# Performance work log

Hardware: AMD Instinct MI355X
Metric: run time of the kernel (lower is better)

## Reference

```python
import jax, jax.numpy as jnp
from jax import lax

D_MODEL = 1024
BATCH = 8
SEQ = 2048
DEPTH = 1
DEC_BATCH = 128
DEC_SEQ = 8

M_HEADS = 4
M_HEAD_DIM = D_MODEL // M_HEADS
M_WIDTH = M_HEADS * M_HEAD_DIM
CONV_W = 4
G_HEADS = 4
G_DK = D_MODEL // (2 * G_HEADS)
G_DV = D_MODEL // G_HEADS
G_KW = G_HEADS * G_DK
G_VW = G_HEADS * G_DV
G_RANK = 16
G_TAU = 16.0
D_FF = 2816
CHUNK = 64
EPS = 1e-6


IN_SPLITS = (M_WIDTH, M_WIDTH, M_WIDTH, 2 * M_HEADS, G_KW, G_KW, G_VW, G_VW, G_RANK, D_MODEL, D_MODEL)
IN_WIDTH = 3 * M_WIDTH + 2 * M_HEADS + 2 * G_KW + 2 * G_VW + G_RANK + 2 * D_MODEL


def _rmsnorm(x, g):
    xf = x.astype(jnp.float32)
    y = xf * lax.rsqrt(jnp.mean(xf * xf, axis=-1, keepdims=True) + EPS)
    return (y * g.astype(jnp.float32)).astype(x.dtype)


def _head_norm(h, g, dtype):
    y = h * lax.rsqrt(jnp.mean(h * h, axis=-1, keepdims=True) + EPS)
    B, H, T, d = h.shape
    y = y.transpose(0, 2, 1, 3).reshape(B, T, H * d)
    return (y * g.astype(jnp.float32)).astype(dtype)


def _swiglu(h, w_up, w_down):
    a, g = jnp.split(h @ w_up, 2, axis=-1)
    return (jax.nn.silu(g) * a) @ w_down


def _causal_conv(u, buf, w, b):
    full = jnp.concatenate([buf.astype(u.dtype), u], axis=1)
    T = u.shape[1]
    y = b
    for j in range(CONV_W):
        y = y + full[:, j:j + T] * w[j]
    return y, full[:, full.shape[1] - (CONV_W - 1):]


def _chunk_len(T):
    return CHUNK if T % CHUNK == 0 else T


def _to_chunks(a, L):
    B, H, T = a.shape[:3]
    a = a.reshape(B, H, T // L, L, *a.shape[3:])
    return jnp.moveaxis(a, 2, 0)


def _mlstm_scan(q, k, v, ig, lf, C0, n0, m0):
    B, H, T, d = q.shape
    L = _chunk_len(T)
    xs = tuple(_to_chunks(a, L) for a in (q, k, v, ig, lf))
    causal = jnp.tril(jnp.ones((L, L), dtype=bool))

    def step(carry, inp):
        C, n, m = carry
        qb, kb, vb, ib, fb = inp
        b = jnp.cumsum(fb, axis=-1)
        m_t = b + jnp.maximum(m[..., None], lax.cummax(ib - b, axis=2))
        inter = jnp.exp(b + m[..., None] - m_t)
        logD = b[..., :, None] - b[..., None, :] + ib[..., None, :] - m_t[..., :, None]
        Dm = jnp.exp(jnp.where(causal, logD, -jnp.inf))
        s = jnp.einsum('bhtd,bhsd->bhts', qb, kb) * Dm
        num = inter[..., None] * jnp.einsum('bhtd,bhed->bhte', qb, C) + jnp.einsum('bhts,bhse->bhte', s, vb)
        den = inter * jnp.einsum('bhtd,bhd->bht', qb, n) + jnp.sum(s, axis=-1)
        h = num / jnp.maximum(jnp.abs(den), jnp.exp(-m_t))[..., None]
        m_L = m_t[..., -1]
        w = jnp.exp(b[..., -1:] - b + ib - m_L[..., None])
        decay = jnp.exp(b[..., -1] + m - m_L)
        C_new = decay[..., None, None] * C + jnp.einsum('bhs,bhse,bhsd->bhed', w, vb, kb)
        n_new = decay[..., None] * n + jnp.einsum('bhs,bhsd->bhd', w, kb)
        return (C_new, n_new, m_L), h

    (C, n, m), hc = lax.scan(step, (C0, n0, m0), xs)
    h = jnp.moveaxis(hc, 0, 2).reshape(B, H, T, d)
    return h, C, n, m


def _gla_scan(q, k, v, la, S0):
    B, H, T, _ = q.shape
    dv = v.shape[-1]
    L = _chunk_len(T)
    xs = tuple(_to_chunks(a, L) for a in (q, k, v, la))
    causal = jnp.tril(jnp.ones((L, L), dtype=bool))[:, :, None]

    def step(S, inp):
        qb, kb, vb, ab = inp
        A = jnp.cumsum(ab, axis=2)
        inter = jnp.einsum('bhtd,bhde->bhte', qb * jnp.exp(A), S)
        diff = jnp.where(causal, A[:, :, :, None, :] - A[:, :, None, :, :], -jnp.inf)
        att = jnp.einsum('bhtd,bhtsd,bhsd->bhts', qb, jnp.exp(diff), kb)
        o = inter + jnp.einsum('bhts,bhse->bhte', att, vb)
        A_L = A[:, :, -1]
        S_new = jnp.exp(A_L)[..., None] * S + jnp.einsum('bhsd,bhse->bhde', kb * jnp.exp(A_L[:, :, None] - A), vb)
        return S_new, o

    S, oc = lax.scan(step, S0, xs)
    o = jnp.moveaxis(oc, 0, 2).reshape(B, H, T, dv)
    return o, S


def _mixer(h, conv_buf, C0, n0, m0, S0, W, l):
    B, T, _ = h.shape
    dt = h.dtype
    f32 = jnp.float32
    proj = h @ W['w_in'][l]
    idx, acc = [], 0
    for wdt in IN_SPLITS[:-1]:
        acc += wdt
        idx.append(acc)
    u_m, v_m, o_m, if_m, q_g, k_g, v_g, r_g, a_g, g_a, g_b = jnp.split(proj, idx, axis=-1)

    c, conv_new = _causal_conv(u_m, conv_buf, W['conv_w'][l], W['conv_b'][l])
    ch = jax.nn.silu(c).reshape(B, T, M_HEADS, M_HEAD_DIM)
    q = jnp.einsum('bthd,hde->bhte', ch, W['w_mq'][l]).astype(f32)
    k = (jnp.einsum('bthd,hde->bhte', ch, W['w_mk'][l]) * (M_HEAD_DIM ** -0.5)).astype(f32)
    v = v_m.reshape(B, T, M_HEADS, M_HEAD_DIM).transpose(0, 2, 1, 3).astype(f32)
    gates = (if_m.reshape(B, T, 2, M_HEADS) + W['b_if'][l]).astype(f32)
    ig = gates[:, :, 0].transpose(0, 2, 1)
    lf = jax.nn.log_sigmoid(gates[:, :, 1]).transpose(0, 2, 1)
    hm, C, n, m = _mlstm_scan(q, k, v, ig, lf, C0.astype(f32), n0.astype(f32), m0.astype(f32))
    hm = jax.nn.sigmoid(o_m) * _head_norm(hm, W['g_mhead'][l], dt)

    qg = (q_g.reshape(B, T, G_HEADS, G_DK).transpose(0, 2, 1, 3) * (G_DK ** -0.5)).astype(f32)
    kg = k_g.reshape(B, T, G_HEADS, G_DK).transpose(0, 2, 1, 3).astype(f32)
    vg = v_g.reshape(B, T, G_HEADS, G_DV).transpose(0, 2, 1, 3).astype(f32)
    la = jax.nn.log_sigmoid((a_g @ W['w_a2'][l] + W['b_a'][l]).astype(f32)) / G_TAU
    la = la.reshape(B, T, G_HEADS, G_DK).transpose(0, 2, 1, 3)
    og, S = _gla_scan(qg, kg, vg, la, S0.astype(f32))
    og = jax.nn.silu(r_g) * _head_norm(og, W['g_ghead'][l], dt)

    y = jax.nn.sigmoid(g_a) * (hm @ W['w_pa'][l]) + jax.nn.sigmoid(g_b) * (og @ W['w_pb'][l])
    out = y @ W['w_o'][l]
    return out, conv_new.astype(dt), C.astype(dt), n.astype(dt), m.astype(dt), S.astype(dt)


def _trunk(x, st_conv, st_C, st_n, st_m, st_S, W):
    convs, Cs, ns, ms, Ss = [], [], [], [], []
    for l in range(DEPTH):
        x = x + 0.5 * _swiglu(_rmsnorm(x, W['g_ffn1'][l]), W['w_ffn1_up'][l], W['w_ffn1_down'][l])
        mix, cv, C, n, m, S = _mixer(_rmsnorm(x, W['g_mix'][l]), st_conv[l], st_C[l], st_n[l], st_m[l], st_S[l], W, l)
        x = x + mix
        x = x + 0.5 * _swiglu(_rmsnorm(x, W['g_ffn2'][l]), W['w_ffn2_up'][l], W['w_ffn2_down'][l])
        convs.append(cv); Cs.append(C); ns.append(n); ms.append(m); Ss.append(S)
    y = _rmsnorm(x, W['g_final'])
    return y, jnp.stack(convs), jnp.stack(Cs), jnp.stack(ns), jnp.stack(ms), jnp.stack(Ss)


def setup_inputs(seed: int = 0) -> dict:
    key = jax.random.key(seed)
    ks = iter(jax.random.split(key, 40))
    nrm = lambda shape, s: jax.random.normal(next(ks), shape, jnp.float32) * s
    gain = lambda shape: 1.0 + nrm(shape, 0.05)
    f_bias = jnp.linspace(3.0, 6.0, M_HEADS, dtype=jnp.float32)
    b_if = jnp.stack([nrm((DEPTH, M_HEADS), 0.1), f_bias + nrm((DEPTH, M_HEADS), 0.1)], axis=1)
    return {
        "x_prompt": nrm((BATCH, SEQ, D_MODEL), 1.0),
        "x_sample": nrm((DEC_BATCH, DEC_SEQ, D_MODEL), 1.0),
        "state_conv": nrm((DEPTH, DEC_BATCH, CONV_W - 1, M_WIDTH), 1.0),
        "state_mlstm_C": nrm((DEPTH, DEC_BATCH, M_HEADS, M_HEAD_DIM, M_HEAD_DIM), 0.1),
        "state_mlstm_n": nrm((DEPTH, DEC_BATCH, M_HEADS, M_HEAD_DIM), 0.1),
        "state_mlstm_m": nrm((DEPTH, DEC_BATCH, M_HEADS), 1.0),
        "state_gla_S": nrm((DEPTH, DEC_BATCH, G_HEADS, G_DK, G_DV), 0.1),
        "g_ffn1": gain((DEPTH, D_MODEL)),
        "w_ffn1_up": nrm((DEPTH, D_MODEL, 2 * D_FF), D_MODEL ** -0.5),
        "w_ffn1_down": nrm((DEPTH, D_FF, D_MODEL), D_FF ** -0.5),
        "g_mix": gain((DEPTH, D_MODEL)),
        "w_in": nrm((DEPTH, D_MODEL, IN_WIDTH), D_MODEL ** -0.5),
        "conv_w": nrm((DEPTH, CONV_W, M_WIDTH), CONV_W ** -0.5),
        "conv_b": nrm((DEPTH, M_WIDTH), 0.02),
        "w_mq": nrm((DEPTH, M_HEADS, M_HEAD_DIM, M_HEAD_DIM), M_HEAD_DIM ** -0.5),
        "w_mk": nrm((DEPTH, M_HEADS, M_HEAD_DIM, M_HEAD_DIM), M_HEAD_DIM ** -0.5),
        "b_if": b_if,
        "g_mhead": gain((DEPTH, M_WIDTH)),
        "w_a2": nrm((DEPTH, G_RANK, G_KW), G_RANK ** -0.5),
        "b_a": nrm((DEPTH, G_KW), 0.1),
        "g_ghead": gain((DEPTH, G_VW)),
        "w_pa": nrm((DEPTH, M_WIDTH, D_MODEL), M_WIDTH ** -0.5),
        "w_pb": nrm((DEPTH, G_VW, D_MODEL), G_VW ** -0.5),
        "w_o": nrm((DEPTH, D_MODEL, D_MODEL), D_MODEL ** -0.5),
        "g_ffn2": gain((DEPTH, D_MODEL)),
        "w_ffn2_up": nrm((DEPTH, D_MODEL, 2 * D_FF), D_MODEL ** -0.5),
        "w_ffn2_down": nrm((DEPTH, D_FF, D_MODEL), D_FF ** -0.5),
        "g_final": gain((D_MODEL,)),
    }


def reference(x_prompt, x_sample, state_conv, state_mlstm_C, state_mlstm_n, state_mlstm_m, state_gla_S,
              g_ffn1, w_ffn1_up, w_ffn1_down, g_mix, w_in, conv_w, conv_b, w_mq, w_mk, b_if, g_mhead,
              w_a2, b_a, g_ghead, w_pa, w_pb, w_o, g_ffn2, w_ffn2_up, w_ffn2_down, g_final):
    W = {
        'g_ffn1': g_ffn1, 'w_ffn1_up': w_ffn1_up, 'w_ffn1_down': w_ffn1_down, 'g_mix': g_mix,
        'w_in': w_in, 'conv_w': conv_w, 'conv_b': conv_b, 'w_mq': w_mq, 'w_mk': w_mk, 'b_if': b_if,
        'g_mhead': g_mhead, 'w_a2': w_a2, 'b_a': b_a, 'g_ghead': g_ghead, 'w_pa': w_pa, 'w_pb': w_pb,
        'w_o': w_o, 'g_ffn2': g_ffn2, 'w_ffn2_up': w_ffn2_up, 'w_ffn2_down': w_ffn2_down, 'g_final': g_final,
    }
    B = x_prompt.shape[0]
    dt = x_prompt.dtype
    z_conv = jnp.zeros((DEPTH, B, CONV_W - 1, M_WIDTH), dt)
    z_C = jnp.zeros((DEPTH, B, M_HEADS, M_HEAD_DIM, M_HEAD_DIM), dt)
    z_n = jnp.zeros((DEPTH, B, M_HEADS, M_HEAD_DIM), dt)
    z_m = jnp.zeros((DEPTH, B, M_HEADS), dt)
    z_S = jnp.zeros((DEPTH, B, G_HEADS, G_DK, G_DV), dt)
    y_prompt, conv_p, C_p, n_p, m_p, S_p = _trunk(x_prompt, z_conv, z_C, z_n, z_m, z_S, W)
    y_sample, conv_s, C_s, n_s, m_s, S_s = _trunk(x_sample, state_conv, state_mlstm_C, state_mlstm_n,
                                                  state_mlstm_m, state_gla_S, W)
    return (y_prompt, y_sample, conv_p, C_p, n_p, m_p, S_p, conv_s, C_s, n_s, m_s, S_s)
```

## Files before the change

kernel.hip:

```cpp
#include <hip/hip_runtime.h>
#include <cstdio>
#include <cstdint>
#include <hip/hip_cooperative_groups.h>
namespace cg = cooperative_groups;
namespace mk {
#define LAS __attribute__((address_space(3)))
#define GAS __attribute__((address_space(1)))
typedef unsigned short bf16_t;
typedef short bf16x8 __attribute__((ext_vector_type(8)));
typedef float f32x4 __attribute__((ext_vector_type(4)));
typedef float f32x2 __attribute__((ext_vector_type(2)));
typedef unsigned u32x4 __attribute__((ext_vector_type(4)));
typedef unsigned u32x2 __attribute__((ext_vector_type(2)));

constexpr int D = 1024, FF = 2816, T_P = 16384, T_S = 1024, T = T_P + T_S, SEQ = 2048, NB = 8, DEC_B = 128, DEC_T = 8;
constexpr int NH = 4, HD = 256, GDK = 128, GDV = 256, GKW = 512, INW = 8216;
constexpr int NWAVES = 8, NTHR = 512;
constexpr float EPS = 1e-6f;
constexpr int NCH_P = T_P / 64;
constexpr int NGRP = T / 64;

__device__ __forceinline__ unsigned f2bf(float f) { unsigned u = __builtin_bit_cast(unsigned, f); return (u + 0x7fffu + ((u >> 16) & 1u)) >> 16; }
typedef __bf16 bf16x2n __attribute__((ext_vector_type(2)));
__device__ __forceinline__ unsigned pk2(float lo, float hi) { const f32x2 v = {lo, hi}; return __builtin_bit_cast(unsigned, __builtin_convertvector(v, bf16x2n)); }
// ... 387 lines not shown
                    for (int bj = 0; bj < 2; ++bj) { const f32x4 a0 = acc[ai][bj][m][0], a1 = acc[ai][bj][m][1]; u32x4 w;
                        w.x = pk2(a0[0] * rs[bj][0], a0[1] * rs[bj][1]); w.y = pk2(a0[2] * rs[bj][2], a0[3] * rs[bj][3]); w.z = pk2(a1[0] * rs[bj][4], a1[1] * rs[bj][5]); w.w = pk2(a1[2] * rs[bj][6], a1[3] * rs[bj][7]);
                        *(u32x4*)(VT + (size_t)vr * T + u.pn * 256 + bj * 128 + wc * 32 + 8 * fq) = w; } }
        }
    }
};
struct EpiQK { static constexpr bool NEEDS_RS = false; static constexpr bool MID_HOOK = false; bf16_t *Q, *K, *KT;
    __device__ __forceinline__ void operator()(EPI_ARGS) const {
        const int row0 = u.pm * 256 + wr * 64 + fr;
#pragma unroll
        for (int ai = 0; ai < 2; ++ai)
#pragma unroll
            for (int m = 0; m < 4; ++m) { const int row = row0 + ai * 128 + m * 16;
#pragma unroll
                for (int bj = 0; bj < 2; ++bj) { const f32x4 v0 = acc[ai][bj][m][0], v1 = acc[ai][bj][m][1]; const int cc = bj * 128 + wc * 32 + 8 * fq;
                    u32x4 w; w.x = pk2(v0[0], v0[1]); w.y = pk2(v0[2], v0[3]); w.z = pk2(v1[0], v1[1]); w.w = pk2(v1[2], v1[3]);
                    if (u.seg == 0) *(u32x4*)((u.pn == 0 ? Q : K) + (size_t)row * D + u.z * 256 + cc) = w;
                    else *(u32x4*)(KT + (size_t)(u.z * 256 + row) * T + u.pn * 256 + cc) = w; } }
    }
};
struct EpiMerge { static constexpr bool NEEDS_RS = false; static constexpr bool MID_HOOK = true; const bf16_t* GA; const bf16_t* GB; bf16_t* Y;
    __device__ __forceinline__ void mid(f32x4 (&acc)[2][2][4][2], const Unit& u, int wr, int wc, int fr, int fq) const {
        int row0 = u.pm * 256 + wr * 64 + fr; asm volatile("" : "+v"(row0));
#pragma unroll
        for (int ai = 0; ai < 2; ++ai)
#pragma unroll
            for (int m = 0; m < 4; ++m) { const int row = row0 + ai * 128 + m * 16;
#pragma unroll
                for (int bj = 0; bj < 2; ++bj) { const size_t off = (size_t)row * D + u.pn * 256 + bj * 128 + wc * 32 + 8 * fq;
                    const u32x4 a = *(const u32x4*)(GA + off), b = *(const u32x4*)(GB + off);
#define RAT(x, y) ((x) * __builtin_amdgcn_rcpf(fmaxf((y), 1e-30f)))
                    const f32x4 r0 = {RAT(bflo(a.x), bflo(b.x)), RAT(bfhi(a.x), bfhi(b.x)), RAT(bflo(a.y), bflo(b.y)), RAT(bfhi(a.y), bfhi(b.y))};
                    const f32x4 r1 = {RAT(bflo(a.z), bflo(b.z)), RAT(bfhi(a.z), bfhi(b.z)), RAT(bflo(a.w), bflo(b.w)), RAT(bfhi(a.w), bfhi(b.w))};
#undef RAT
                    acc[ai][bj][m][0] = acc[ai][bj][m][0] * r0; acc[ai][bj][m][1] = acc[ai][bj][m][1] * r1; }
                asm volatile("" ::: "memory"); }
    }
    __device__ __forceinline__ void operator()(EPI_ARGS) const {
        const int row0 = u.pm * 256 + wr * 64 + fr;
#pragma unroll
        for (int ai = 0; ai < 2; ++ai)
#pragma unroll
            for (int m = 0; m < 4; ++m) { const int row = row0 + ai * 128 + m * 16;
#pragma unroll
                for (int bj = 0; bj < 2; ++bj) { const size_t off = (size_t)row * D + u.pn * 256 + bj * 128 + wc * 32 + 8 * fq;
                    const u32x4 b = *(const u32x4*)(GB + off);
                    const f32x4 y0 = acc[ai][bj][m][0] * (f32x4){fmaxf(bflo(b.x), 1e-30f), fmaxf(bfhi(b.x), 1e-30f), fmaxf(bflo(b.y), 1e-30f), fmaxf(bfhi(b.y), 1e-30f)};
                    const f32x4 y1 = acc[ai][bj][m][1] * (f32x4){fmaxf(bflo(b.z), 1e-30f), fmaxf(bfhi(b.z), 1e-30f), fmaxf(bflo(b.w), 1e-30f), fmaxf(bfhi(b.w), 1e-30f)};
                    u32x4 w; w.x = pk2(y0[0], y0[1]); w.y = pk2(y0[2], y0[3]); w.z = pk2(y1[0], y1[1]); w.w = pk2(y1[2], y1[3]); *(u32x4*)(Y + off) = w; } }
    }
};
constexpr size_t SC_STRIDE = (size_t)NH * T;
__device__ __forceinline__ void p4_conv(const P& p, size_t gtid, size_t gsz) {
    const bf16_t* U = DOP(const bf16_t, DO_U); bf16_t* CH = DOP(bf16_t, DO_CH);
    const float* cw = p.in[12]; const float* cb = p.in[13]; const float* stc = p.in[2];
    const int c8 = (int)(gtid & 127) * 8; const int rstep = (int)(gsz >> 7);
    float wt[4][8], bs[8];
#pragma unroll
    for (int j = 0; j < 4; ++j) { const f32x4 w0 = *(const f32x4*)(cw + j * D + c8), w1 = *(const f32x4*)(cw + j * D + c8 + 4); wt[j][0] = w0[0]; wt[j][1] = w0[1]; wt[j][2] = w0[2]; wt[j][3] = w0[3]; wt[j][4] = w1[0]; wt[j][5] = w1[1]; wt[j][6] = w1[2]; wt[j][7] = w1[3]; }
    { const f32x4 b0 = *(const f32x4*)(cb + c8), b1 = *(const f32x4*)(cb + c8 + 4); bs[0] = b0[0]; bs[1] = b0[1]; bs[2] = b0[2]; bs[3] = b0[3]; bs[4] = b1[0]; bs[5] = b1[1]; bs[6] = b1[2]; bs[7] = b1[3]; }
#pragma unroll 2
    for (int row = (int)(gtid >> 7); row < T; row += rstep) {
        int t, Tl, seq; if (row < T_P) { t = row & (SEQ - 1); Tl = SEQ; seq = row >> 11; } else { t = (row - T_P) & 7; Tl = DEC_T; seq = (row - T_P) >> 3; }
        float a[8];
#pragma unroll
        for (int i = 0; i < 8; ++i) a[i] = bs[i];
        u32x4 ucur = {0u, 0u, 0u, 0u};
#pragma unroll
        for (int j = 0; j < 4; ++j) { const int tt = t - 3 + j; float uv[8];
            if (tt >= 0) { const u32x4 w = *(const u32x4*)(U + (size_t)(row - 3 + j) * D + c8); if (j == 3) ucur = w;
                uv[0] = bflo(w.x); uv[1] = bfhi(w.x); uv[2] = bflo(w.y); uv[3] = bfhi(w.y); uv[4] = bflo(w.z); uv[5] = bfhi(w.z); uv[6] = bflo(w.w); uv[7] = bfhi(w.w); }
            else if (row >= T_P) { const float* s = stc + ((size_t)seq * 3 + (3 + tt)) * D + c8; const f32x4 s0 = *(const f32x4*)s, s1 = *(const f32x4*)(s + 4);
                uv[0] = s0[0]; uv[1] = s0[1]; uv[2] = s0[2]; uv[3] = s0[3]; uv[4] = s1[0]; uv[5] = s1[1]; uv[6] = s1[2]; uv[7] = s1[3]; }
            else {
#pragma unroll
                for (int i = 0; i < 8; ++i) uv[i] = 0.f; }
#pragma unroll
            for (int i = 0; i < 8; ++i) a[i] += uv[i] * wt[j][i]; }
        u32x4 o; o.x = pk2(silu_(a[0]), silu_(a[1])); o.y = pk2(silu_(a[2]), silu_(a[3])); o.z = pk2(silu_(a[4]), silu_(a[5])); o.w = pk2(silu_(a[6]), silu_(a[7]));
        *(u32x4*)(CH + (size_t)row * D + c8) = o;
        if (t >= Tl - 3) { float* co = (row < T_P ? p.out + O_CONVP : p.out + O_CONVS) + ((size_t)seq * 3 + (t - (Tl - 3))) * D + c8;
            *(f32x4*)co = (f32x4){bflo(ucur.x), bfhi(ucur.x), bflo(ucur.y), bfhi(ucur.y)}; *(f32x4*)(co + 4) = (f32x4){bflo(ucur.z), bfhi(ucur.z), bflo(ucur.w), bfhi(ucur.w)}; }
    }
}
__device__ __forceinline__ void p4_gates(const P& p, LAS unsigned char* lds, int bid, int tid) {
    const float* GATES = WSP(const float, M_GATES); float* SC = WSP(float, M_SC); const float* bif = p.in[16];
    const int lane = tid & 63, w = __builtin_amdgcn_readfirstlane(tid >> 6);
    if (bid < 32) {
        const int b = bid >> 2, h = bid & 3; LAS float* sum = (LAS float*)lds; LAS float* mp = sum + 64;
        const float bi = bif[h], bfg = bif[NH + h]; float a[4], bb[4], cm[4];
#pragma unroll
        for (int j = 0; j < 4; ++j) { const int c = 4 * w + j, row = b * SEQ + c * 64 + lane;
            const float gi = GATES[(size_t)row * 32 + h] + bi, gf = GATES[(size_t)row * 32 + NH + h] + bfg;
            float x = logsigmoid_(gf);
#pragma unroll
            for (int o = 1; o < 64; o <<= 1) { const float y = __shfl_up(x, o, 64); if (lane >= o) x += y; }
            float m = gi - x; a[j] = m;
#pragma unroll
            for (int o = 1; o < 64; o <<= 1) { const float y = __shfl_up(m, o, 64); if (lane >= o) m = fmaxf(m, y); }
            bb[j] = x; cm[j] = m; if (lane == 63) { sum[2 * c] = x; sum[2 * c + 1] = m; } }
        __syncthreads();
        if (tid == 0) { float m = 0.f; for (int c = 0; c < 32; ++c) { mp[c] = m; m = sum[2 * c] + fmaxf(m, sum[2 * c + 1]); } p.out[O_MP + (size_t)b * NH + h] = m; }
        __syncthreads();
#pragma unroll
        for (int j = 0; j < 4; ++j) { const int c = 4 * w + j, row = b * SEQ + c * 64 + lane; const float mprev = mp[c];
            const float Mt = fmaxf(mprev, cm[j]), mt = bb[j] + Mt, ML = __shfl(Mt, 63, 64); const size_t o = (size_t)h * T + row;
            SC[o] = a[j]; SC[SC_STRIDE + o] = Mt; SC[2 * SC_STRIDE + o] = expf(mprev - Mt); SC[3 * SC_STRIDE + o] = expf(a[j] - ML); SC[4 * SC_STRIDE + o] = expf(-mt); }
        __syncthreads();
    } else if (bid < 40) {
        const int job = (bid - 32) * 8 + w, h = job & 3, li = lane & 7, seq = (job >> 2) * 8 + (lane >> 3), row = T_P + seq * 8 + li;
        const float mprev = p.in[5][seq * NH + h];
        const float gi = GATES[(size_t)row * 32 + h] + bif[h], gf = GATES[(size_t)row * 32 + NH + h] + bif[NH + h];
        float b = logsigmoid_(gf);
#pragma unroll
        for (int o = 1; o < 8; o <<= 1) { const float x = __shfl_up(b, o, 8); if (li >= o) b += x; }
        const float a = gi - b; float cm = a;
#pragma unroll
        for (int o = 1; o < 8; o <<= 1) { const float x = __shfl_up(cm, o, 8); if (li >= o) cm = fmaxf(cm, x); }
        const float Mt = fmaxf(mprev, cm), mt = b + Mt, ML = __shfl(Mt, 7, 8), bL = __shfl(b, 7, 8); const size_t o = (size_t)h * T + row;
        SC[o] = a; SC[SC_STRIDE + o] = Mt; SC[2 * SC_STRIDE + o] = expf(mprev - Mt); SC[3 * SC_STRIDE + o] = expf(a - ML); SC[4 * SC_STRIDE + o] = expf(-mt);
        if (li == 7) p.out[O_MS + (size_t)seq * NH + h] = bL + ML;
    }
}
__device__ __forceinline__ void p4_gla(const P& p, int bid, int G, int tid) {
    const float* GATES = WSP(const float, M_GATES); const bf16_t* QG = DOP(const bf16_t, DO_QG); const bf16_t* KG = DOP(const bf16_t, DO_KG);
    bf16_t* QT = WSP(bf16_t, A_QT); bf16_t* KTn = WSP(bf16_t, G_KT); bf16_t* KTT = WSP(bf16_t, G_KTT); float* EAL = WSP(float, M_EAL);
    const int c = tid;
    float w2[16];
#pragma unroll
    for (int r = 0; r < 16; ++r) w2[r] = p.in[18][r * GKW + c];
    const float ba = p.in[19][c];
    for (int g = G - 1 - bid; g < NGRP; g += G) {
        const bool smp = g >= NCH_P; float A = 0.f;
        for (int t8 = 0; t8 < 8; ++t8) {
            unsigned kp[4] = {0u, 0u, 0u, 0u}; float eA = 1.f;
            if (smp) A = 0.f;
#pragma unroll
            for (int j = 0; j < 8; ++j) {
                const int row = g * 64 + t8 * 8 + j;
                const f32x4* ag = (const f32x4*)(GATES + (size_t)row * 32 + 8); float s = ba;
#pragma unroll
                for (int r4 = 0; r4 < 4; ++r4) { const f32x4 a4 = ag[r4]; s += a4[0] * w2[4 * r4] + a4[1] * w2[4 * r4 + 1] + a4[2] * w2[4 * r4 + 2] + a4[3] * w2[4 * r4 + 3]; }
                A += (fminf(s, 0.f) - __logf(1.f + __expf(-fabsf(s)))) * 0.0625f;
                const float q = bf2f(QG[(size_t)row * GKW + c]), k = bf2f(KG[(size_t)row * GKW + c]);
                eA = __expf(A); const float kt = k * __expf(-A);
                QT[(size_t)row * GKW + c] = (bf16_t)f2bf(q * 0.08838834764831845f * eA);
                const unsigned kb = f2bf(kt); KTn[(size_t)row * GKW + c] = (bf16_t)kb;
                if (j & 1) kp[j >> 1] |= kb << 16; else kp[j >> 1] = kb;
            }
            { u32x4 w = {kp[0], kp[1], kp[2], kp[3]}; *(u32x4*)(KTT + (size_t)c * T + g * 64 + t8 * 8) = w; }
            if (smp) EAL[(size_t)(256 + (g - NCH_P) * 8 + t8) * GKW + c] = eA;
            else if (t8 == 7) EAL[(size_t)g * GKW + c] = eA;
        }
    }
}

#define MFMA16(a, b, c) __builtin_amdgcn_mfma_f32_16x16x32_bf16(a, b, c, 0, 0, 0)
#define LBAR() do { asm volatile("s_waitcnt lgkmcnt(0)" ::: "memory"); __builtin_amdgcn_s_barrier(); asm volatile("" ::: "memory"); } while (0)
template <bool ML>
__device__ __forceinline__ void scan_prompt(const P& p, LAS unsigned char* lds, int b, int h, int es) {
    constexpr int DK = ML ? 256 : 128, ES = ML ? 64 : 128, NE = ML ? 80 : 128, NET = NE / 16, NDT = DK / 128  , KS = DK / 32;
    constexpr int QS = DK * 2 + 32, VS = 160;
    constexpr int OFF_Q = 0, OFF_K = OFF_Q + 64 * QS, OFF_V = OFF_K + 64 * QS, OFF_S = OFF_V + NE * VS, OFF_C = OFF_S + 64 * VS, OFF_SC = OFF_C + NE * QS;
    static_assert(OFF_SC + 1280 <= 140 * 1024, "scan LDS");
    constexpr int TPW = ML ? 3 : 4;
    constexpr int QPT = 64 * (DK / 8) / NTHR, VPT = ES * 8 / NTHR;
    int tid_ = threadIdx.x; asm volatile("" : "+v"(tid_));
    const int tid = tid_, w = __builtin_amdgcn_readfirstlane(tid >> 6), lane = tid & 63, fr = lane & 15, fq = lane >> 4;
    const size_t row0 = (size_t)b * SEQ;
    const bf16_t* Qg = ML ? WSP(const bf16_t, A_Q) + row0 * D + h * 256 : WSP(const bf16_t, A_QT) + row0 * GKW + h * 128;
    const bf16_t* Kg = ML ? WSP(const bf16_t, A_K) + row0 * D + h * 256 : WSP(const bf16_t, G_KT) + row0 * GKW + h * 128;
    constexpr int LDQ = ML ? D : GKW;
    const bf16_t* VTg = WSP(const bf16_t, WS_VT) + (size_t)((ML ? 0 : 1024) + h * 256 + es * ES) * T + row0;
    const bf16_t* KTg = (ML ? WSP(const bf16_t, WS_KT) + (size_t)(h * 256) * T : WSP(const bf16_t, G_KTT) + (size_t)(h * 128) * T) + row0;
    const float* SC = WSP(const float, M_SC) + (size_t)h * T + row0;
    const float* EALg = WSP(const float, M_EAL) + (size_t)(b * 32) * GKW + h * 128;
    bf16_t* OUT = ML ? WSP(bf16_t, WS_HN) : DOP(bf16_t, DO_OG);
    LAS float* scal = (LAS float*)(lds + OFF_SC);
    for (int i = tid; i < NE * QS / 4; i += NTHR) ((LAS unsigned*)(lds + OFF_C))[i] = 0u;
    for (int i = tid; i < 64 * VS / 4; i += NTHR) ((LAS unsigned*)(lds + OFF_S))[i] = 0u;
    if (ML) for (int i = tid; i < 16 * VS / 4; i += NTHR) ((LAS unsigned*)(lds + OFF_V + ES * VS))[i] = (i < VS / 4) ? 0x3f803f80u : 0u;
    f32x4 accC[NDT][NET];
#pragma unroll
    for (int a = 0; a < NDT; ++a)
#pragma unroll
        for (int e = 0; e < NET; ++e) accC[a][e] = (f32x4){0.f, 0.f, 0.f, 0.f};
    u32x4 sq[QPT], sk[QPT], sv[VPT]; float ssc = 0.f;
#define STAGE_LOAD(c_) do { const size_t r0_ = (size_t)(c_) * 64; \
        _Pragma("unroll") for (int j = 0; j < QPT; ++j) { const int i = tid + NTHR * j, rr = i / (DK / 8), cc = i % (DK / 8); sq[j] = *(const u32x4*)(Qg + (r0_ + rr) * LDQ + cc * 8); sk[j] = *(const u32x4*)(Kg + (r0_ + rr) * LDQ + cc * 8); } \
        _Pragma("unroll") for (int j = 0; j < VPT; ++j) { const int i = tid + NTHR * j, rr = i >> 3, cc = i & 7; sv[j] = *(const u32x4*)(VTg + (size_t)rr * T + r0_ + cc * 8); } \
        if (ML) { if (tid < 320) ssc = SC[(size_t)((tid >> 6) == 3 ? 4 : ((tid >> 6) == 4 ? 3 : (tid >> 6))) * SC_STRIDE + r0_ + (tid & 63)]; } else if (tid < 128) ssc = EALg[(size_t)(c_) * GKW + tid]; } while (0)
#define STAGE_WRITE() do { \
        _Pragma("unroll") for (int j = 0; j < QPT; ++j) { const int i = tid + NTHR * j, rr = i / (DK / 8), cc = i % (DK / 8); *(LAS u32x4*)(lds + OFF_Q + rr * QS + cc * 16) = sq[j]; *(LAS u32x4*)(lds + OFF_K + rr * QS + cc * 16) = sk[j]; } \
        _Pragma("unroll") for (int j = 0; j < VPT; ++j) { const int i = tid + NTHR * j, rr = i >> 3, cc = i & 7; *(LAS u32x4*)(lds + OFF_V + rr * VS + cc * 16) = sv[j]; } \
        if (tid < (ML ? 320 : 128)) scal[tid] = ssc; } while (0)
    STAGE_LOAD(0); STAGE_WRITE(); LBAR();
    for (int c = 0; c < 32; ++c) {
        const size_t r0 = (size_t)c * 64;
        if (c + 1 < 32) STAGE_LOAD(c + 1);
        bf16x8 kt[NDT][2];
#pragma unroll
        for (int a = 0; a < NDT; ++a)
#pragma unroll
            for (int ks = 0; ks < 2; ++ks) kt[a][ks] = *(const bf16x8*)(KTg + (size_t)(16 * (NDT * w + a) + fr) * T + r0 + ks * 32 + 8 * fq);
        if (w < 6) {
            const int st = w < 2 ? 0 : (w == 2 ? 1 : (w == 3 ? 2 : (w == 4 ? 1 : 3))), tt0 = w == 0 ? 0 : (w == 2 ? 1 : (w >= 4 ? 3 : 2)); const int ntl = w < 4 ? 2 : 1;
// ... 222 lines not shown
#pragma unroll
    for (int j = 0; j < 4; ++j) g[j] = g4[64 * j];
#pragma unroll 2
    for (int row = gw; row < T; row += NGW) {
        f32x4* xr = (f32x4*)(p.out + (size_t)row * D) + lane; f32x4 v[4]; float s = 0.f;
#pragma unroll
        for (int j = 0; j < 4; ++j) { v[j] = xr[64 * j]; s += (v[j].x * v[j].x + v[j].y * v[j].y) + (v[j].z * v[j].z + v[j].w * v[j].w); }
        const float rs = 1.f / sqrtf(wave_sum(s) * (1.f / D) + EPS);
#pragma unroll
        for (int j = 0; j < 4; ++j) xr[64 * j] = v[j] * rs * g[j];
    }
}
constexpr int LDS_BYTES = 147456;
constexpr int CW_CNT = 64;
constexpr int CW_BAR = 1024;
constexpr int CTL_ZERO_BYTES = 32768;
#ifndef MK_PH_LO
#define MK_PH_LO 0
#endif
#ifndef MK_PH_HI
#define MK_PH_HI 99
#endif
#ifndef MK_REP
#define MK_REP 0
#endif
__global__ void __launch_bounds__(NTHR, 2) mk_fwd(P p) {
    cg::grid_group grid = cg::this_grid();
    extern __shared__ __attribute__((aligned(16))) unsigned char lds_raw[];
    LAS unsigned char* lds = (LAS unsigned char*)lds_raw;
    const int bid = blockIdx.x, G = gridDim.x, NGW = G * NWAVES; const size_t gsz = (size_t)G * NTHR;
    if (threadIdx.x < 4) ((LAS unsigned*)(lds + 140 * 1024 + 16))[threadIdx.x] = 0u;
    __syncthreads();
    const XcdBarrier xbar = xcd_barrier_post((unsigned*)(p.ws + WS_CTL) + CW_BAR, (volatile LAS unsigned*)(lds + 140 * 1024 + 16));
#define GRID_BAR() xcd_barrier(xbar)
#define TIDX() int tid = threadIdx.x; asm volatile("" : "+v"(tid)); const int lane = tid & 63, wave = __builtin_amdgcn_readfirstlane(tid >> 6), gw = bid * NWAVES + wave; const size_t gtid = (size_t)bid * NTHR + tid; (void)lane; (void)gw; (void)gtid
    float* SSQ = WSP(float, M_SSQ); float* XRES = p.out;
    bf16_t* XBF = WSP(bf16_t, WS_XBF); bf16_t* ACT = WSP(bf16_t, WS_ACT);
    constexpr int NM = T / 256;
#define PH(k) (MK_PH_LO <= (k) && (k) <= MK_PH_HI)
#define PHASE_BEGIN(k) _Pragma("nounroll") for (int rep_ = 0; rep_ <= ((MK_REP >> (k)) & 1); ++rep_) { if (rep_) GRID_BAR(); if (PH(k)) {
#define PHASE_END } }
    PHASE_BEGIN(0) TIDX(); p0_prologue(p, lds, gw, NGW, wave, lane); PHASE_END
    grid.sync();
    PHASE_BEGIN(1) pg8::Gemm g{XBF, WSP(bf16_t, W_UP1), nullptr, nullptr, D, D, D, 0, 0}; pg8::Sched S; S.init(NM, 2 * FF / 256, 1, 0, 0, 0, G, bid);
        EpiUp E{SSQ, ACT}; pg8::gemm_phase(lds, g, S, E); PHASE_END
    GRID_BAR();
    PHASE_BEGIN(2) pg8::Gemm g{ACT, WSP(bf16_t, W_DN1), nullptr, nullptr, FF, FF, FF, 0, 0}; pg8::Sched S; S.init(NM, D / 256, 1, 0, 0, 0, G, bid);
        EpiRes<0> E{XBF, XRES, SSQ, 0.5f}; pg8::gemm_phase(lds, g, S, E); PHASE_END
    GRID_BAR();
    PHASE_BEGIN(3) const bf16_t* Wi = WSP(bf16_t, W_IN); pg8::Gemm g{XBF, Wi, Wi + (size_t)6400 * D, XBF, D, D, D, 0, 0}; pg8::Sched S; S.init(NM, 25, 1, 8, NM, 1, G, bid);
        EpiIn E{SSQ, DOP(bf16_t, DO_U), WSP(bf16_t, S_SIGO), DOP(bf16_t, DO_QG), DOP(bf16_t, DO_KG), WSP(bf16_t, S_SILUR), WSP(bf16_t, S_SIGA), WSP(bf16_t, S_SIGB), WSP(bf16_t, WS_VT), WSP(float, M_GATES)};
        pg8::gemm_phase(lds, g, S, E); PHASE_END
    GRID_BAR();
    PHASE_BEGIN(4) TIDX(); p4_gates(p, lds, bid, tid); p4_gla(p, bid, G, tid); { const int ncb = G > 32 ? G - 16 : G; if (bid < ncb) p4_conv(p, gtid, (size_t)ncb * NTHR); } PHASE_END
    GRID_BAR();
    PHASE_BEGIN(5) const bf16_t* Wqk = WSP(bf16_t, W_QK); const bf16_t* CH = DOP(bf16_t, DO_CH); pg8::Gemm g{CH, Wqk, Wqk + (size_t)256 * D, CH, D, D, 256, 256, 256}; pg8::Sched S; S.init(NM, 2, 4, 1, NM, 4, G, bid);
        EpiQK E{WSP(bf16_t, A_Q), WSP(bf16_t, A_K), WSP(bf16_t, WS_KT)}; pg8::gemm_phase(lds, g, S, E); PHASE_END
    GRID_BAR();
    PHASE_BEGIN(6) p5_scan(p, lds, bid, G, (unsigned*)(p.ws + WS_CTL) + CW_CNT + rep_, rep_ ? MK_SCAN_PARTS : 3); PHASE_END
    GRID_BAR();
    PHASE_BEGIN(7) TIDX(); p5b_norm(p, gw, NGW, lane); PHASE_END
    GRID_BAR();
    PHASE_BEGIN(8) pg8::Gemm g{WSP(bf16_t, A_Q), WSP(bf16_t, W_PA), nullptr, nullptr, 2 * D, 2 * D, 2 * D, 0, 0}; pg8::Sched S; S.init(NM, D / 256, 1, 0, 0, 0, G, bid);
        EpiMerge E{WSP(bf16_t, S_SIGA), WSP(bf16_t, S_SIGB), WSP(bf16_t, WS_KT)}; pg8::gemm_phase(lds, g, S, E); PHASE_END
    GRID_BAR();
    PHASE_BEGIN(9) pg8::Gemm g{WSP(bf16_t, WS_KT), WSP(bf16_t, W_O), nullptr, nullptr, D, D, D, 0, 0}; pg8::Sched S; S.init(NM, D / 256, 1, 0, 0, 0, G, bid);
        EpiRes<0> E{XBF, XRES, SSQ, 1.0f}; pg8::gemm_phase(lds, g, S, E); PHASE_END
    GRID_BAR();
    PHASE_BEGIN(10) pg8::Gemm g{XBF, WSP(bf16_t, W_UP2), nullptr, nullptr, D, D, D, 0, 0}; pg8::Sched S; S.init(NM, 2 * FF / 256, 1, 0, 0, 0, G, bid);
        EpiUp E{SSQ, ACT}; pg8::gemm_phase(lds, g, S, E); PHASE_END
    GRID_BAR();
    PHASE_BEGIN(11) pg8::Gemm g{ACT, WSP(bf16_t, W_DN2), nullptr, nullptr, FF, FF, FF, 0, 0}; pg8::Sched S; S.init(NM, D / 256, 1, 0, 0, 0, G, bid);
        EpiRes<1> E{XBF, XRES, SSQ, 0.5f}; pg8::gemm_phase(lds, g, S, E); PHASE_END
    GRID_BAR();
#ifdef MK_EXTRA_SYNCS
    for (int i_ = 0; i_ < MK_EXTRA_SYNCS; ++i_) GRID_BAR();
#endif
    PHASE_BEGIN(12) TIDX(); p10_final(p, gw, NGW, lane); PHASE_END
#undef PH
#undef TIDX
#undef PHASE_BEGIN
#undef PHASE_END
#undef GRID_BAR
}
}

static int mk_launch(void* const* d_in, const int* in_sizes, int n_in, void* d_out, int out_size, void* d_ws, size_t ws_size, hipStream_t stream) {
    static int grid = 0;
    if (grid == 0) {
        if (n_in != 28 || (size_t)out_size != mk::O_END || ws_size < mk::WS_END) { fprintf(stderr, "kernel_launch: built for 28 inputs, %zu outputs, >= %zu bytes of workspace; got n_in %d, out %d, ws %zu; nothing launched\n", (size_t)mk::O_END, (size_t)mk::WS_END, n_in, out_size, ws_size); grid = -1; return -1; }
        int dev = 0, cus = 0, per_cu = 0;
        if (hipGetDevice(&dev) != hipSuccess || hipDeviceGetAttribute(&cus, hipDeviceAttributeMultiprocessorCount, dev) != hipSuccess) { grid = -1; return -1; }
        if (hipFuncSetAttribute((const void*)mk::mk_fwd, hipFuncAttributeMaxDynamicSharedMemorySize, mk::LDS_BYTES) != hipSuccess) { fprintf(stderr, "kernel_launch: hipFuncSetAttribute failed\n"); grid = -1; return -1; }
        if (hipOccupancyMaxActiveBlocksPerMultiprocessor(&per_cu, (const void*)mk::mk_fwd, mk::NTHR, mk::LDS_BYTES) != hipSuccess || per_cu < 1) { fprintf(stderr, "kernel_launch: occupancy query reports %d blocks per CU\n", per_cu); grid = -1; (void)hipGetLastError(); return -1; }
        grid = cus;
    }
    if (grid < 0) return -1;
    if (hipMemsetAsync((char*)d_ws + mk::WS_CTL, 0, mk::CTL_ZERO_BYTES, stream) != hipSuccess) return -1;
    mk::P prm{}; for (int i = 0; i < 28; ++i) prm.in[i] = (const float*)d_in[i]; prm.out = (float*)d_out; prm.ws = (unsigned char*)d_ws;
    void* args[] = {&prm};
    const hipError_t e = hipLaunchCooperativeKernel((const void*)mk::mk_fwd, dim3(grid), dim3(mk::NTHR), args, mk::LDS_BYTES, stream);
    if (e != hipSuccess) { fprintf(stderr, "cooperative launch failed: %s (grid %d)\n", hipGetErrorString(e), grid); return -1; }
    return 0;
}
extern "C" void kernel_launch(void* const* d_in, const int* in_sizes, int n_in, void* d_out, int out_size, void* d_ws, size_t ws_size, hipStream_t stream) {
    (void)mk_launch(d_in, in_sizes, n_in, d_out, out_size, d_ws, ws_size, stream);
}
// ... 1 lines not shown
```

Before: 1.713 ms.

## Restructure GLA prep and conv phase for vectorized, coalesced memory access

The GLA prep loop used to do per-channel scalar bf16 loads and stores of q/k. It now computes the cumulative log-decay per channel into LDS, then reads and writes q/k with 16-byte vectors, and builds the transposed K through an LDS tile so the KTT stores are coalesced. The causal conv now handles 8 consecutive rows per thread with a sliding window, so each input row is loaded once instead of four times. In exchange the GLA loop adds extra barriers and LDS traffic. A debug macro also lets parts of phase 4 be toggled on repeat runs.

```diff
diff --git a/kernel.hip b/kernel.hip
--- a/kernel.hip
+++ b/kernel.hip
@@ -463,35 +463,41 @@
 };
 constexpr size_t SC_STRIDE = (size_t)NH * T;
 __device__ __forceinline__ void p4_conv(const P& p, size_t gtid, size_t gsz) {
-    const bf16_t* U = DOP(const bf16_t, DO_U); bf16_t* CH = DOP(bf16_t, DO_CH);
-    const float* cw = p.in[12]; const float* cb = p.in[13]; const float* stc = p.in[2];
-    const int c8 = (int)(gtid & 127) * 8; const int rstep = (int)(gsz >> 7);
+    const bf16_t* __restrict__ U = DOP(const bf16_t, DO_U); bf16_t* __restrict__ CH = DOP(bf16_t, DO_CH);
+    const float* __restrict__ cw = p.in[12]; const float* __restrict__ cb = p.in[13]; const float* __restrict__ stc = p.in[2];
+    const int c8 = (int)(gtid & 127) * 8; const int bstep = (int)(gsz >> 7);
     float wt[4][8], bs[8];
 #pragma unroll
     for (int j = 0; j < 4; ++j) { const f32x4 w0 = *(const f32x4*)(cw + j * D + c8), w1 = *(const f32x4*)(cw + j * D + c8 + 4); wt[j][0] = w0[0]; wt[j][1] = w0[1]; wt[j][2] = w0[2]; wt[j][3] = w0[3]; wt[j][4] = w1[0]; wt[j][5] = w1[1]; wt[j][6] = w1[2]; wt[j][7] = w1[3]; }
     { const f32x4 b0 = *(const f32x4*)(cb + c8), b1 = *(const f32x4*)(cb + c8 + 4); bs[0] = b0[0]; bs[1] = b0[1]; bs[2] = b0[2]; bs[3] = b0[3]; bs[4] = b1[0]; bs[5] = b1[1]; bs[6] = b1[2]; bs[7] = b1[3]; }
-#pragma unroll 2
-    for (int row = (int)(gtid >> 7); row < T; row += rstep) {
-        int t, Tl, seq; if (row < T_P) { t = row & (SEQ - 1); Tl = SEQ; seq = row >> 11; } else { t = (row - T_P) & 7; Tl = DEC_T; seq = (row - T_P) >> 3; }
-        float a[8];
-#pragma unroll
-        for (int i = 0; i < 8; ++i) a[i] = bs[i];
-        u32x4 ucur = {0u, 0u, 0u, 0u};
-#pragma unroll
-        for (int j = 0; j < 4; ++j) { const int tt = t - 3 + j; float uv[8];
-            if (tt >= 0) { const u32x4 w = *(const u32x4*)(U + (size_t)(row - 3 + j) * D + c8); if (j == 3) ucur = w;
-                uv[0] = bflo(w.x); uv[1] = bfhi(w.x); uv[2] = bflo(w.y); uv[3] = bfhi(w.y); uv[4] = bflo(w.z); uv[5] = bfhi(w.z); uv[6] = bflo(w.w); uv[7] = bfhi(w.w); }
-            else if (row >= T_P) { const float* s = stc + ((size_t)seq * 3 + (3 + tt)) * D + c8; const f32x4 s0 = *(const f32x4*)s, s1 = *(const f32x4*)(s + 4);
-                uv[0] = s0[0]; uv[1] = s0[1]; uv[2] = s0[2]; uv[3] = s0[3]; uv[4] = s1[0]; uv[5] = s1[1]; uv[6] = s1[2]; uv[7] = s1[3]; }
-            else {
-#pragma unroll
-                for (int i = 0; i < 8; ++i) uv[i] = 0.f; }
-#pragma unroll
-            for (int i = 0; i < 8; ++i) a[i] += uv[i] * wt[j][i]; }
-        u32x4 o; o.x = pk2(silu_(a[0]), silu_(a[1])); o.y = pk2(silu_(a[2]), silu_(a[3])); o.z = pk2(silu_(a[4]), silu_(a[5])); o.w = pk2(silu_(a[6]), silu_(a[7]));
-        *(u32x4*)(CH + (size_t)row * D + c8) = o;
-        if (t >= Tl - 3) { float* co = (row < T_P ? p.out + O_CONVP : p.out + O_CONVS) + ((size_t)seq * 3 + (t - (Tl - 3))) * D + c8;
-            *(f32x4*)co = (f32x4){bflo(ucur.x), bfhi(ucur.x), bflo(ucur.y), bfhi(ucur.y)}; *(f32x4*)(co + 4) = (f32x4){bflo(ucur.z), bfhi(ucur.z), bflo(ucur.w), bfhi(ucur.w)}; }
+    for (int rb = (int)(gtid >> 7); rb < T / 8; rb += bstep) {
+        const int row0 = rb * 8; int t0, Tl, seq; if (row0 < T_P) { t0 = row0 & (SEQ - 1); Tl = SEQ; seq = row0 >> 11; } else { t0 = 0; Tl = DEC_T; seq = (row0 - T_P) >> 3; }
+        u32x4 ur[11];
+#pragma unroll
+        for (int i = 0; i < 11; ++i) { if (i >= 3 || t0 > 0) ur[i] = *(const u32x4*)(U + (size_t)(row0 - 3 + i) * D + c8); else ur[i] = (u32x4){0u, 0u, 0u, 0u}; }
+        float h[3][8];
+        const bool st_halo = (t0 == 0) && (row0 >= T_P);
+#pragma unroll
+        for (int i = 0; i < 3; ++i) { if (st_halo) { const float* s_ = stc + ((size_t)seq * 3 + i) * D + c8; const f32x4 s0 = *(const f32x4*)s_, s1 = *(const f32x4*)(s_ + 4); h[i][0] = s0[0]; h[i][1] = s0[1]; h[i][2] = s0[2]; h[i][3] = s0[3]; h[i][4] = s1[0]; h[i][5] = s1[1]; h[i][6] = s1[2]; h[i][7] = s1[3]; }
+            else { h[i][0] = bflo(ur[i].x); h[i][1] = bfhi(ur[i].x); h[i][2] = bflo(ur[i].y); h[i][3] = bfhi(ur[i].y); h[i][4] = bflo(ur[i].z); h[i][5] = bfhi(ur[i].z); h[i][6] = bflo(ur[i].w); h[i][7] = bfhi(ur[i].w); } }
+        float win[4][8];
+#pragma unroll
+        for (int i = 0; i < 3; ++i)
+#pragma unroll
+            for (int k = 0; k < 8; ++k) win[i][k] = h[i][k];
+#pragma unroll
+        for (int r = 0; r < 8; ++r) { const u32x4 w = ur[3 + r];
+            win[3][0] = bflo(w.x); win[3][1] = bfhi(w.x); win[3][2] = bflo(w.y); win[3][3] = bfhi(w.y); win[3][4] = bflo(w.z); win[3][5] = bfhi(w.z); win[3][6] = bflo(w.w); win[3][7] = bfhi(w.w);
+            float a[8];
+#pragma unroll
+            for (int k = 0; k < 8; ++k) a[k] = bs[k] + win[0][k] * wt[0][k] + win[1][k] * wt[1][k] + win[2][k] * wt[2][k] + win[3][k] * wt[3][k];
+            u32x4 o; o.x = pk2(silu_(a[0]), silu_(a[1])); o.y = pk2(silu_(a[2]), silu_(a[3])); o.z = pk2(silu_(a[4]), silu_(a[5])); o.w = pk2(silu_(a[6]), silu_(a[7]));
+            *(u32x4*)(CH + (size_t)(row0 + r) * D + c8) = o;
+            const int t = t0 + r;
+            if (t >= Tl - 3) { float* co = (row0 < T_P ? p.out + O_CONVP : p.out + O_CONVS) + ((size_t)seq * 3 + (t - (Tl - 3))) * D + c8;
+                *(f32x4*)co = (f32x4){win[3][0], win[3][1], win[3][2], win[3][3]}; *(f32x4*)(co + 4) = (f32x4){win[3][4], win[3][5], win[3][6], win[3][7]}; }
+#pragma unroll
+            for (int k = 0; k < 8; ++k) { win[0][k] = win[1][k]; win[1][k] = win[2][k]; win[2][k] = win[3][k]; } }
     }
 }
 __device__ __forceinline__ void p4_gates(const P& p, LAS unsigned char* lds, int bid, int tid) {
@@ -533,9 +539,11 @@
         if (li == 7) p.out[O_MS + (size_t)seq * NH + h] = bL + ML;
     }
 }
-__device__ __forceinline__ void p4_gla(const P& p, int bid, int G, int tid) {
-    const float* GATES = WSP(const float, M_GATES); const bf16_t* QG = DOP(const bf16_t, DO_QG); const bf16_t* KG = DOP(const bf16_t, DO_KG);
-    bf16_t* QT = WSP(bf16_t, A_QT); bf16_t* KTn = WSP(bf16_t, G_KT); bf16_t* KTT = WSP(bf16_t, G_KTT); float* EAL = WSP(float, M_EAL);
+__device__ __forceinline__ void p4_gla(const P& p, LAS unsigned char* lds, int bid, int G, int tid) {
+    const float* __restrict__ GATES = WSP(const float, M_GATES); const bf16_t* __restrict__ QG = DOP(const bf16_t, DO_QG); const bf16_t* __restrict__ KG = DOP(const bf16_t, DO_KG);
+    bf16_t* __restrict__ QT = WSP(bf16_t, A_QT); bf16_t* __restrict__ KTn = WSP(bf16_t, G_KT); bf16_t* __restrict__ KTT = WSP(bf16_t, G_KTT); float* __restrict__ EAL = WSP(float, M_EAL);
+    LAS float* As = (LAS float*)lds;
+    LAS bf16_t* Kt = (LAS bf16_t*)(lds + 131072);
     const int c = tid;
     float w2[16];
 #pragma unroll
@@ -543,26 +551,44 @@
     const float ba = p.in[19][c];
     for (int g = G - 1 - bid; g < NGRP; g += G) {
         const bool smp = g >= NCH_P; float A = 0.f;
-        for (int t8 = 0; t8 < 8; ++t8) {
-            unsigned kp[4] = {0u, 0u, 0u, 0u}; float eA = 1.f;
-            if (smp) A = 0.f;
-#pragma unroll
-            for (int j = 0; j < 8; ++j) {
-                const int row = g * 64 + t8 * 8 + j;
-                const f32x4* ag = (const f32x4*)(GATES + (size_t)row * 32 + 8); float s = ba;
-#pragma unroll
-                for (int r4 = 0; r4 < 4; ++r4) { const f32x4 a4 = ag[r4]; s += a4[0] * w2[4 * r4] + a4[1] * w2[4 * r4 + 1] + a4[2] * w2[4 * r4 + 2] + a4[3] * w2[4 * r4 + 3]; }
-                A += (fminf(s, 0.f) - __logf(1.f + __expf(-fabsf(s)))) * 0.0625f;
-                const float q = bf2f(QG[(size_t)row * GKW + c]), k = bf2f(KG[(size_t)row * GKW + c]);
-                eA = __expf(A); const float kt = k * __expf(-A);
-                QT[(size_t)row * GKW + c] = (bf16_t)f2bf(q * 0.08838834764831845f * eA);
-                const unsigned kb = f2bf(kt); KTn[(size_t)row * GKW + c] = (bf16_t)kb;
-                if (j & 1) kp[j >> 1] |= kb << 16; else kp[j >> 1] = kb;
-            }
-            { u32x4 w = {kp[0], kp[1], kp[2], kp[3]}; *(u32x4*)(KTT + (size_t)c * T + g * 64 + t8 * 8) = w; }
-            if (smp) EAL[(size_t)(256 + (g - NCH_P) * 8 + t8) * GKW + c] = eA;
-            else if (t8 == 7) EAL[(size_t)g * GKW + c] = eA;
+#pragma unroll 8
+        for (int t = 0; t < 64; ++t) {
+            const int row = g * 64 + t;
+            if (smp && (t & 7) == 0) A = 0.f;
+            const f32x4* ag = (const f32x4*)(GATES + (size_t)row * 32 + 8); float s_ = ba;
+#pragma unroll
+            for (int r4 = 0; r4 < 4; ++r4) { const f32x4 a4 = ag[r4]; s_ += a4[0] * w2[4 * r4] + a4[1] * w2[4 * r4 + 1] + a4[2] * w2[4 * r4 + 2] + a4[3] * w2[4 * r4 + 3]; }
+            A += (fminf(s_, 0.f) - __logf(1.f + __expf(-fabsf(s_)))) * 0.0625f;
+            As[t * 512 + c] = A;
+            if (smp) { if ((t & 7) == 7) EAL[(size_t)(256 + (g - NCH_P) * 8 + (t >> 3)) * GKW + c] = __expf(A); } else if (t == 63) EAL[(size_t)g * GKW + c] = __expf(A);
         }
+        __syncthreads();
+        { const int cc = (tid & 63) * 8;
+#pragma unroll 4
+          for (int j = 0; j < 8; ++j) { const int t = (tid >> 6) + 8 * j; const size_t off = (size_t)(g * 64 + t) * GKW + cc;
+              const u32x4 qw = *(const u32x4*)(QG + off), kw = *(const u32x4*)(KG + off);
+              const f32x4 a0 = *(const LAS f32x4*)(As + t * 512 + cc), a1 = *(const LAS f32x4*)(As + t * 512 + cc + 4);
+              float e[8] = {__expf(a0[0]), __expf(a0[1]), __expf(a0[2]), __expf(a0[3]), __expf(a1[0]), __expf(a1[1]), __expf(a1[2]), __expf(a1[3])};
+              float qv[8] = {bflo(qw.x), bfhi(qw.x), bflo(qw.y), bfhi(qw.y), bflo(qw.z), bfhi(qw.z), bflo(qw.w), bfhi(qw.w)};
+              float kv[8] = {bflo(kw.x), bfhi(kw.x), bflo(kw.y), bfhi(kw.y), bflo(kw.z), bfhi(kw.z), bflo(kw.w), bfhi(kw.w)};
+#pragma unroll
+              for (int i = 0; i < 8; ++i) { qv[i] = qv[i] * 0.08838834764831845f * e[i]; kv[i] = kv[i] * __builtin_amdgcn_rcpf(e[i]); }
+              u32x4 qo, ko; qo.x = pk2(qv[0], qv[1]); qo.y = pk2(qv[2], qv[3]); qo.z = pk2(qv[4], qv[5]); qo.w = pk2(qv[6], qv[7]); ko.x = pk2(kv[0], kv[1]); ko.y = pk2(kv[2], kv[3]); ko.z = pk2(kv[4], kv[5]); ko.w = pk2(kv[6], kv[7]);
+              *(u32x4*)(QT + off) = qo; *(u32x4*)(KTn + off) = ko; } }
+        for (int strip = 0; strip < 8; ++strip) {
+            __syncthreads();
+            { const int t = tid >> 3, cc = (tid & 7) * 8, ch = strip * 64 + cc; const size_t off = (size_t)(g * 64 + t) * GKW + ch;
+              const u32x4 kw = *(const u32x4*)(KG + off);
+              const f32x4 a0 = *(const LAS f32x4*)(As + t * 512 + ch), a1 = *(const LAS f32x4*)(As + t * 512 + ch + 4);
+              float kv[8] = {bflo(kw.x), bfhi(kw.x), bflo(kw.y), bfhi(kw.y), bflo(kw.z), bfhi(kw.z), bflo(kw.w), bfhi(kw.w)};
+              const float e[8] = {__expf(-a0[0]), __expf(-a0[1]), __expf(-a0[2]), __expf(-a0[3]), __expf(-a1[0]), __expf(-a1[1]), __expf(-a1[2]), __expf(-a1[3])};
+#pragma unroll
+              for (int i = 0; i < 8; ++i) Kt[(cc + i) * 72 + t] = (bf16_t)(pk2(kv[i] * e[i], 0.f) & 0xffffu); }
+            __syncthreads();
+            { const int cr = tid >> 3, t8 = (tid & 7) * 8; const u32x4 w = *(const LAS u32x4*)(Kt + cr * 72 + t8);
+              *(u32x4*)(KTT + (size_t)(strip * 64 + cr) * T + g * 64 + t8) = w; }
+        }
+        __syncthreads();
     }
 }
 
@@ -891,7 +917,10 @@
         EpiIn E{SSQ, DOP(bf16_t, DO_U), WSP(bf16_t, S_SIGO), DOP(bf16_t, DO_QG), DOP(bf16_t, DO_KG), WSP(bf16_t, S_SILUR), WSP(bf16_t, S_SIGA), WSP(bf16_t, S_SIGB), WSP(bf16_t, WS_VT), WSP(float, M_GATES)};
         pg8::gemm_phase(lds, g, S, E); PHASE_END
     GRID_BAR();
-    PHASE_BEGIN(4) TIDX(); p4_gates(p, lds, bid, tid); p4_gla(p, bid, G, tid); { const int ncb = G > 32 ? G - 16 : G; if (bid < ncb) p4_conv(p, gtid, (size_t)ncb * NTHR); } PHASE_END
+    #ifndef MK_P4_PARTS
+#define MK_P4_PARTS 7
+#endif
+    PHASE_BEGIN(4) TIDX(); const int pp_ = rep_ ? MK_P4_PARTS : 7; if (pp_ & 1) p4_gates(p, lds, bid, tid); if (pp_ & 2) p4_gla(p, lds, bid, G, tid); if (pp_ & 4) { const int ncb = G > 32 ? G - 16 : G; if (bid < ncb) p4_conv(p, gtid, (size_t)ncb * NTHR); } PHASE_END
     GRID_BAR();
     PHASE_BEGIN(5) const bf16_t* Wqk = WSP(bf16_t, W_QK); const bf16_t* CH = DOP(bf16_t, DO_CH); pg8::Gemm g{CH, Wqk, Wqk + (size_t)256 * D, CH, D, D, 256, 256, 256}; pg8::Sched S; S.init(NM, 2, 4, 1, NM, 4, G, bid);
         EpiQK E{WSP(bf16_t, A_Q), WSP(bf16_t, A_K), WSP(bf16_t, WS_KT)}; pg8::gemm_phase(lds, g, S, E); PHASE_END
```

Measured after the change: 1.663 ms. -2.9%, faster.
